# Kernel optimization log

Hardware: AMD Instinct MI355X
Metric: run time of the kernel (lower is better)

Reference implementation:

```python
import jax, jax.numpy as jnp
from jax import lax

D_MODEL = 1024
BATCH = 16
SEQ = 2048
DEPTH = 2

GRID_W = 64
CTX_LEN = 256
EPS = 1e-6
RET_HEADS = 4
RET_DK = 64
RET_DV = 128
RET_CHUNK = 128
RET_DECAY_EXP = (5.0, 7.0, 9.0, 11.0)
RET_ROPE_BASE = 10000.0
POOL_GROUPS = 4
POOL_GW = 128
POOL_WINDOWS = (2, 4, 8, 16)
ATT_HEADS = 8
ATT_KV_HEADS = 2
ATT_HD = 64
ATT_WINDOW = 128
ATT_BLOCK = 128
ROPE_BASE = 10000.0
MLP_HIDDEN = 4 * D_MODEL
N_BRANCH = 3

RET_QK_W = RET_HEADS * RET_DK
RET_V_W = RET_HEADS * RET_DV
ATT_Q_W = ATT_HEADS * ATT_HD
ATT_KV_W = ATT_KV_HEADS * ATT_HD
POOL_W = POOL_GROUPS * POOL_GW
CTX_SIDE_SIZES = (RET_QK_W, RET_V_W, ATT_KV_W, ATT_KV_W)
QUERY_SIDE_SIZES = (RET_QK_W, RET_V_W, ATT_Q_W, POOL_W, N_BRANCH * D_MODEL)
IN_SIZES = CTX_SIDE_SIZES + QUERY_SIDE_SIZES
CTX_SIDE_COLS = sum(CTX_SIDE_SIZES)
IN_COLS = sum(IN_SIZES)


F32 = jnp.float32


def rmsnorm(x, w=None):
    xf = x.astype(F32)
    y = xf * lax.rsqrt(jnp.mean(xf * xf, axis=-1, keepdims=True) + EPS)
    if w is not None:
        y = y * w.astype(F32)
    return y.astype(x.dtype)


def modulate(h, shift, scale):
    return h * (1 + scale) + shift


def split_cols(z, sizes):
    out, start = [], 0
    for s in sizes:
        out.append(z[..., start:start + s])
        start += s
    return out


def heads(t, n):
    return t.reshape(t.shape[0], t.shape[1], n, -1)


def rope(x, pos, base):
    half = x.shape[-1] // 2
    freq = base ** (-jnp.arange(half, dtype=F32) / half)
    ang = pos.astype(F32)[:, None] * freq[None, :]
    cos, sin = jnp.cos(ang)[:, None, :], jnp.sin(ang)[:, None, :]
    x1, x2 = x[..., :half].astype(F32), x[..., half:].astype(F32)
    return jnp.concatenate([x1 * cos - x2 * sin, x1 * sin + x2 * cos], axis=-1).astype(x.dtype)


def axial_rope(x, row, col):
    h = x.shape[-1] // 2
    return jnp.concatenate([rope(x[..., :h], row, ROPE_BASE), rope(x[..., h:], col, ROPE_BASE)], axis=-1)


def retention_scan(q, k, v, log_gamma, r0):
    B, L, H, dk = q.shape
    dv = v.shape[-1]
    C = RET_CHUNK
    n = L // C
    qc = q.reshape(B, n, C, H, dk)
    kc = k.reshape(B, n, C, H, dk)
    vc = v.reshape(B, n, C, H, dv)
    idx = jnp.arange(C, dtype=F32)
    rel = idx[:, None] - idx[None, :]
    decay = jnp.where(rel[None] >= 0, jnp.exp(jnp.maximum(rel, 0.0)[None] * log_gamma[:, None, None]), 0.0).astype(q.dtype)
    scores = jnp.einsum('bnihd,bnjhd->bnhij', qc, kc) * decay
    y_inner = jnp.einsum('bnhij,bnjhe->bnihe', scores, vc)
    zeta = jnp.exp((C - 1 - idx)[:, None] * log_gamma[None, :]).astype(q.dtype)
    u = jnp.einsum('bnjhd,jh,bnjhe->nbhde', kc, zeta, vc)
    chunk_decay = jnp.exp(C * log_gamma).astype(q.dtype)[:, None, None]

    def step(r, u_i):
        return chunk_decay * r + u_i, r

    r_final, r_prev = lax.scan(step, r0, u)
    xi = jnp.exp((idx + 1)[:, None] * log_gamma[None, :]).astype(q.dtype)
    y_cross = jnp.einsum('bnihd,ih,nbhde->bnihe', qc, xi, r_prev)
    return (y_inner + y_cross).reshape(B, L, H, dv), r_final


def retention_final_state(k, v, log_gamma):
    L = k.shape[1]
    w = jnp.exp((L - 1 - jnp.arange(L, dtype=F32))[:, None] * log_gamma[None, :]).astype(k.dtype)
    return jnp.einsum('blhd,lh,blhe->bhde', k, w, v)


def bidir_retention(q, k, v, log_gamma, r0_f, r0_b):
    y_f, r_f = retention_scan(q, k, v, log_gamma[0], r0_f)
    y_b, r_b = retention_scan(q[:, ::-1], k[:, ::-1], v[:, ::-1], log_gamma[1], r0_b)
    return y_f + y_b[:, ::-1], r_f, r_b


def retention_output(y, g):
    B, L = y.shape[:2]
    return jax.nn.silu(g) * rmsnorm(y).reshape(B, L, RET_V_W)


def multiscale_pool(u, w_grp, scale):
    B, L, _ = u.shape
    ug = u.reshape(B, L, POOL_GROUPS, POOL_GW)
    cs = jnp.cumsum(ug.astype(F32), axis=1)
    cs = jnp.concatenate([jnp.zeros_like(cs[:, :1]), cs], axis=1)
    t = jnp.arange(L)
    means = []
    for g, w in enumerate(POOL_WINDOWS):
        lo = jnp.clip(t - w // 2, 0, L)
        hi = jnp.clip(t + w // 2, 0, L)
        csg = cs[:, :, g]
        means.append((csg[:, hi] - csg[:, lo]) / (hi - lo).astype(F32)[:, None])
    pooled = jnp.stack(means, axis=2).astype(u.dtype)
    mixed = jnp.einsum('blgc,gcd->blgd', pooled - ug, w_grp)
    return mixed.reshape(B, L, POOL_W) * scale


def softmax_with_sink(logits, sink):
    lf = logits.astype(F32)
    s = jnp.broadcast_to(sink.astype(F32).reshape(ATT_KV_HEADS, -1, 1, 1), lf.shape[:-1] + (1,))
    p = jax.nn.softmax(jnp.concatenate([lf, s], axis=-1), axis=-1)
    return p[..., :-1]


def context_attention(q, k, v, sink):
    B, L, H, dh = q.shape
    G = H // ATT_KV_HEADS
    qg = q.reshape(B, L, ATT_KV_HEADS, G, dh)
    s = jnp.einsum('bikgd,bjkd->bkgij', qg, k) * dh ** -0.5
    p = softmax_with_sink(s, sink).astype(v.dtype)
    return jnp.einsum('bkgij,bjkd->bikgd', p, v).reshape(B, L, H * dh)


def windowed_attention(q, k, v, kc, vc, sink):
    B, S, H, dh = q.shape
    nb = S // ATT_BLOCK
    G = H // ATT_KV_HEADS
    scale = dh ** -0.5
    qb = q.reshape(B, nb, ATT_BLOCK, ATT_KV_HEADS, G, dh)

    def band(t):
        tb = t.reshape(B, nb, ATT_BLOCK, ATT_KV_HEADS, dh)
        tp = jnp.pad(tb, ((0, 0), (1, 1), (0, 0), (0, 0), (0, 0)))
        return jnp.concatenate([tp[:, :-2], tp[:, 1:-1], tp[:, 2:]], axis=2)

    kb, vb = band(k), band(v)
    blk = jnp.arange(nb)[:, None]
    qpos = blk * ATT_BLOCK + jnp.arange(ATT_BLOCK)[None, :]
    kpos = (blk - 1) * ATT_BLOCK + jnp.arange(3 * ATT_BLOCK)[None, :]
    valid = ((jnp.abs(qpos[:, :, None] - kpos[:, None, :]) <= ATT_WINDOW)
             & (kpos[:, None, :] >= 0) & (kpos[:, None, :] < S))
    s_loc = jnp.einsum('bnikgd,bnjkd->bnkgij', qb, kb) * scale
    s_loc = jnp.where(valid[None, :, None, None], s_loc, -jnp.inf)
    s_ctx = jnp.einsum('bnikgd,bjkd->bnkgij', qb, kc) * scale
    p = softmax_with_sink(jnp.concatenate([s_loc, s_ctx], axis=-1), sink).astype(v.dtype)
    nl = 3 * ATT_BLOCK
    o = (jnp.einsum('bnkgij,bnjkd->bnikgd', p[..., :nl], vb)
         + jnp.einsum('bnkgij,bjkd->bnikgd', p[..., nl:], vc))
    return o.reshape(B, S, H * dh)


def merge_branches(y_ret, y_pool, y_att, gates, w_ret_out, w_pool_out, w_attn_out, w_out):
    g_r, g_p, g_a = split_cols(jax.nn.sigmoid(gates), (D_MODEL,) * N_BRANCH)
    y = g_r * (y_ret @ w_ret_out) + g_p * (y_pool @ w_pool_out) + g_a * (y_att @ w_attn_out)
    return y @ w_out


def sq_relu_mlp(h, w1, w2):
    return jnp.square(jax.nn.relu(h @ w1)) @ w2


def setup_inputs(seed: int = 0) -> dict:
    key = jax.random.key(seed)
    ks = jax.random.split(key, 21)

    def nrm(k, shape, fan_in):
        return jax.random.normal(k, shape, F32) * fan_in ** -0.5

    def near_one(k, shape):
        return 1.0 + 0.02 * jax.random.normal(k, shape, F32)

    return {
        'x': jax.random.normal(ks[0], (BATCH, SEQ, D_MODEL), F32),
        'c': jax.random.normal(ks[1], (BATCH, D_MODEL), F32),
        'ctx': jax.random.normal(ks[2], (BATCH, CTX_LEN, D_MODEL), F32),
        'c_ctx': jax.random.normal(ks[3], (D_MODEL,), F32),
        'norm1_w': near_one(ks[4], (DEPTH, D_MODEL)),
        'norm2_w': near_one(ks[5], (DEPTH, D_MODEL)),
        'ada_w': nrm(ks[6], (DEPTH, D_MODEL, 6 * D_MODEL), D_MODEL),
        'ada_b': 0.02 * jax.random.normal(ks[7], (DEPTH, 6 * D_MODEL), F32),
        'w_in': nrm(ks[8], (DEPTH, D_MODEL, IN_COLS), D_MODEL),
        'ret_decay': jnp.asarray(RET_DECAY_EXP, F32)[None, None, :]
                     + 0.1 * jax.random.normal(ks[9], (DEPTH, 2, RET_HEADS), F32),
        'pool_w': nrm(ks[10], (DEPTH, POOL_GROUPS, POOL_GW, POOL_GW), POOL_GW),
        'pool_scale': near_one(ks[11], (DEPTH, POOL_W)),
        'q_norm_w': near_one(ks[12], (DEPTH, ATT_HD)),
        'k_norm_w': near_one(ks[13], (DEPTH, ATT_HD)),
        'attn_sink': 0.5 * jax.random.normal(ks[14], (DEPTH, ATT_HEADS), F32),
        'w_ret_out': nrm(ks[15], (DEPTH, RET_V_W, D_MODEL), RET_V_W),
        'w_pool_out': nrm(ks[16], (DEPTH, POOL_W, D_MODEL), POOL_W),
        'w_attn_out': nrm(ks[17], (DEPTH, ATT_Q_W, D_MODEL), ATT_Q_W),
        'w_out': nrm(ks[18], (DEPTH, D_MODEL, D_MODEL), D_MODEL),
        'w_mlp1': nrm(ks[19], (DEPTH, D_MODEL, MLP_HIDDEN), D_MODEL),
        'w_mlp2': nrm(ks[20], (DEPTH, MLP_HIDDEN, D_MODEL), MLP_HIDDEN),
    }


def reference(x, c, ctx, c_ctx, norm1_w, norm2_w, ada_w, ada_b, w_in, ret_decay, pool_w, pool_scale,
              q_norm_w, k_norm_w, attn_sink, w_ret_out, w_pool_out, w_attn_out, w_out, w_mlp1, w_mlp2):
    B, S, _ = x.shape
    ROWS = S // GRID_W
    row = jnp.repeat(jnp.arange(ROWS), GRID_W)
    col = jnp.tile(jnp.arange(GRID_W), ROWS)
    seq_pos = jnp.arange(S)
    xc = ctx
    for l in range(DEPTH):
        last = l == DEPTH - 1
        log_gamma = jnp.log1p(-jnp.exp2(-ret_decay[l].astype(F32)))
        mod_x = jax.nn.silu(c) @ ada_w[l] + ada_b[l]
        sh1, sc1, g1, sh2, sc2, g2 = [m[:, None, :] for m in split_cols(mod_x, (D_MODEL,) * 6)]
        mod_c = jax.nn.silu(c_ctx) @ ada_w[l] + ada_b[l]
        csh1, csc1, cg1, csh2, csc2, cg2 = split_cols(mod_c, (D_MODEL,) * 6)

        uc = modulate(rmsnorm(xc, norm1_w[l]), csh1, csc1)
        if last:
            rk_c, rv_c, ak_c, av_c = split_cols(uc @ w_in[l][:, :CTX_SIDE_COLS], CTX_SIDE_SIZES)
        else:
            rk_c, rv_c, ak_c, av_c, rq_c, rg_c, aq_c, pu_c, gt_c = split_cols(uc @ w_in[l], IN_SIZES)
        rk_c = heads(rk_c, RET_HEADS) * RET_DK ** -0.5
        rv_c = heads(rv_c, RET_HEADS)
        ak_c = rmsnorm(heads(ak_c, ATT_KV_HEADS), k_norm_w[l])
        av_c = heads(av_c, ATT_KV_HEADS)
        if last:
            r_f = retention_final_state(rk_c, rv_c, log_gamma[0])
            r_b = retention_final_state(rk_c[:, ::-1], rv_c[:, ::-1], log_gamma[1])
        else:
            zero = jnp.zeros((B, RET_HEADS, RET_DK, RET_DV), rv_c.dtype)
            yr_c, r_f, r_b = bidir_retention(heads(rq_c, RET_HEADS), rk_c, rv_c, log_gamma, zero, zero)
            ya_c = context_attention(rmsnorm(heads(aq_c, ATT_HEADS), q_norm_w[l]), ak_c, av_c, attn_sink[l])
            yp_c = multiscale_pool(pu_c, pool_w[l], pool_scale[l])
            mix_c = merge_branches(retention_output(yr_c, rg_c), yp_c, ya_c, gt_c,
                                   w_ret_out[l], w_pool_out[l], w_attn_out[l], w_out[l])

        ux = modulate(rmsnorm(x, norm1_w[l]), sh1, sc1)
        rk, rv, ak, av, rq, rg, aq, pu, gt = split_cols(ux @ w_in[l], IN_SIZES)
        rq = rope(heads(rq, RET_HEADS), seq_pos, RET_ROPE_BASE)
# ... rest of the reference not shown
```

## Files before the change

kernel.hip:

```cpp
#include <hip/hip_runtime.h>
#include <hip/hip_cooperative_groups.h>
#include <cstdio>
namespace cg = cooperative_groups;

#define DEVI __device__ __forceinline__
#define LAS __attribute__((address_space(3)))
typedef unsigned short bf16_t;
typedef short bf16x8 __attribute__((ext_vector_type(8)));
typedef float f32x4 __attribute__((ext_vector_type(4)));
typedef unsigned u32x4 __attribute__((ext_vector_type(4)));
typedef unsigned u32x2 __attribute__((ext_vector_type(2)));

constexpr int DM = 1024, NB = 16, SEQ = 2048, LCTX = 256, NLAT = NB * SEQ, NCTX = NB * LCTX, RT_ = NLAT + NCTX;
constexpr int ZM = 2816, ZGW = 3072, INC = 5888, HID = 4096;
constexpr int C_RK = 0, C_RV = 256, C_AK = 768, C_AV = 896, C_RQ = 1024, C_RG = 1280, C_AQ = 1792, C_PU = 2304;
constexpr float EPS = 1e-6f;
constexpr int NTHREADS = 512;
constexpr int LDS_BYTES = 131072;
constexpr int LDS_TOTAL = LDS_BYTES + 16;

constexpr size_t OFF_ZG = 0;
constexpr size_t OFF_YB = OFF_ZG + (size_t)RT_ * ZGW * 2;
constexpr size_t OFF_UB = OFF_YB + (size_t)RT_ * 1536 * 2;
constexpr size_t OFF_XC = OFF_UB + (size_t)RT_ * 1024 * 2;
// ... 90 lines not shown
struct EpiMerge {
    static constexpr bool PERM = true;
    const bf16_t* Gt; bf16_t* O;
    DEVI bool keep(const Unit& u) const { return u.pb < 2; }
    DEVI void operator()(f32x4 (&acc)[2][2][4][2], const Unit& u, int wr, int wc, int fr, int fq) const {
        const int row0 = u.pm * BM + wr * 64 + fr, col0 = u.pn * BM + wc * 32 + 8 * fq;
        const bool mid = u.pb < 2;
#pragma unroll
        for (int ai = 0; ai < 2; ++ai) {
            u32x4 ga[4][2], gb[4][2];
#pragma unroll
            for (int m = 0; m < 4; ++m)
#pragma unroll
                for (int bj = 0; bj < 2; ++bj) { const bf16_t* gp = Gt + (size_t)(row0 + ai * HALF + m * 16) * ZGW + u.pb * 1024 + col0 + bj * HALF;
                    ga[m][bj] = *(const u32x4*)gp; gb[m][bj] = mid ? *(const u32x4*)(gp + 1024) : (u32x4){0x3f803f80u, 0x3f803f80u, 0x3f803f80u, 0x3f803f80u}; }
#pragma unroll
            for (int m = 0; m < 4; ++m)
#pragma unroll
                for (int bj = 0; bj < 2; ++bj) {
                    const u32x4 a = ga[m][bj], b = gb[m][bj];
                    float sc[8];
                    sc[0] = bflo(b.x) * __builtin_amdgcn_rcpf(bflo(a.x)); sc[1] = bfhi(b.x) * __builtin_amdgcn_rcpf(bfhi(a.x)); sc[2] = bflo(b.y) * __builtin_amdgcn_rcpf(bflo(a.y)); sc[3] = bfhi(b.y) * __builtin_amdgcn_rcpf(bfhi(a.y));
                    sc[4] = bflo(b.z) * __builtin_amdgcn_rcpf(bflo(a.z)); sc[5] = bfhi(b.z) * __builtin_amdgcn_rcpf(bfhi(a.z)); sc[6] = bflo(b.w) * __builtin_amdgcn_rcpf(bflo(a.w)); sc[7] = bfhi(b.w) * __builtin_amdgcn_rcpf(bfhi(a.w));
                    f32x4 v0 = acc[ai][bj][m][0], v1 = acc[ai][bj][m][1];
#pragma unroll
                    for (int j = 0; j < 4; ++j) { v0[j] *= sc[j]; v1[j] *= sc[4 + j]; }
                    if (mid) { acc[ai][bj][m][0] = v0; acc[ai][bj][m][1] = v1; }
                    else { u32x4 w; w.x = cvt_pk_bf16(v0[0], v0[1]); w.y = cvt_pk_bf16(v0[2], v0[3]); w.z = cvt_pk_bf16(v1[0], v1[1]); w.w = cvt_pk_bf16(v1[2], v1[3]);
                        *(u32x4*)(O + (size_t)(row0 + ai * HALF + m * 16) * DM + col0 + bj * HALF) = w; }
                }
        }
    }
};
struct EpiRes {
    static constexpr bool PERM = false;
    Params p; int l, goff;
    int in_is_stream;
    int emit;
    DEVI bool keep(const Unit&) const { return false; }
    DEVI void operator()(f32x4 (&acc)[2][2][4][2], const Unit& u, int wr, int wc, int fr, int fq) const {
        const int row0 = u.pm * BM + wr * 64 + fr, col0 = u.pn * BM + wc * 32 + 4 * fq;
        const float* gr = modrow(p, l, u.pm * BM) + goff + col0;
        f32x4 gv[2][2];
#pragma unroll
        for (int bj = 0; bj < 2; ++bj)
#pragma unroll
            for (int n = 0; n < 2; ++n) gv[bj][n] = *(const f32x4*)(gr + bj * HALF + n * 16);
        f32x4 av[2][2];
        if (emit) { const int bi = u.pm * BM < NLAT ? (u.pm * BM) >> 11 : 16; const float* ar = (const float*)(p.ws + OFF_A2) + (size_t)(l * 17 + bi) * 1024 + col0;
#pragma unroll
            for (int bj = 0; bj < 2; ++bj)
#pragma unroll
                for (int n = 0; n < 2; ++n) av[bj][n] = *(const f32x4*)(ar + bj * HALF + n * 16); }
        constexpr int DEPTH = 2;
        f32x4 xq[8][2][2];
#define ER_LOAD(GI) do { const int r_ = row0 + ((GI) >> 2) * HALF + ((GI) & 3) * 16; \
            const float* xi_ = (in_is_stream ? (const float*)xrow_out(p, r_) : xrow_in(p, l, r_)) + col0; \
            _Pragma("unroll") for (int bj = 0; bj < 2; ++bj) _Pragma("unroll") for (int n = 0; n < 2; ++n) xq[GI][bj][n] = *(const f32x4*)(xi_ + bj * HALF + n * 16); } while (0)
#pragma unroll
        for (int gi = 0; gi < DEPTH; ++gi) ER_LOAD(gi);
#pragma unroll
        for (int gi = 0; gi < 8; ++gi) {
            if (gi + DEPTH < 8) ER_LOAD(gi + DEPTH);
            const int ai = gi >> 2, m = gi & 3; const int r = row0 + ai * HALF + m * 16; float* xo = xrow_out(p, r) + col0;
            float ssp = 0.f;
#pragma unroll
            for (int bj = 0; bj < 2; ++bj)
#pragma unroll
                for (int n = 0; n < 2; ++n) { const f32x4 xn = xq[gi][bj][n] + gv[bj][n] * acc[ai][bj][m][n]; *(f32x4*)(xo + bj * HALF + n * 16) = xn;
                    if (emit) { ssp += xn[0] * xn[0] + xn[1] * xn[1] + xn[2] * xn[2] + xn[3] * xn[3];
                        const f32x4 ua = xn * av[bj][n]; u32x2 w; w.x = cvt_pk_bf16(ua[0], ua[1]); w.y = cvt_pk_bf16(ua[2], ua[3]);
                        *(u32x2*)((bf16_t*)(p.ws + OFF_U2) + (size_t)r * DM + col0 + bj * HALF + n * 16) = w; } }
            if (emit) { ssp += __shfl_xor(ssp, 16); ssp += __shfl_xor(ssp, 32); if (fq == 0) atomicAdd((float*)(p.ws + OFF_SSQ2) + (size_t)l * RT_ + r, ssp); }
        }
#undef ER_LOAD
    }
};

template <class Epi>
DEVI void gemm_phase(const int wv, LAS unsigned char* lds, const Gemm g, const Order& S, const Epi& E) {
    const int tid = opaque_tid(wv), wid = wv, lane = tid & 63, wr = wid >> 2, wc = wid & 3, fr = lane & 15, fq = lane >> 4;
    const int K = g.K, nt = K / BK;
    unsigned voffA[2], voffB[2];
#pragma unroll
    for (int i = 0; i < 2; ++i) { int R, C; stage_rc(tid * 16 + i * 8192, R, C); const int Rb = Epi::PERM ? ((R & ~31) + perm32(R & 31)) : R;
        voffA[i] = (unsigned)(R * g.lda + C) * 2u; voffB[i] = (unsigned)(Rb * g.ldb + C) * 2u; }
    const size_t kstep = (size_t)(BK * 2);
    const size_t hstepA = (size_t)HALF * g.lda * 2, hstepB = (size_t)HALF * g.ldb * 2;
    const size_t tstepA = 2 * hstepA, tstepB = 2 * hstepB;
    const unsigned ldsw = (unsigned)wid * 1024u;
    const int aoff = lds_byte(wr * 64 + fr, fq * 8), boff = lds_byte(wc * 32 + fr, fq * 8);
#define PG8_SA(b, h) (((b) * 2 + (h)) * HTB)
#define PG8_SB(b, h) ((4 + (b) * 2 + (h)) * HTB)
#define PG8_STAGE(bufoff, gbase, voff) do { _Pragma("unroll") for (int _i = 0; _i < 2; ++_i) \
        __builtin_amdgcn_global_load_lds((const unsigned*)((const char*)(gbase) + (voff)[_i]), (LAS unsigned*)(lds + (bufoff) + ldsw + _i * 8192), 16, 0, 0); } while (0)
#define PG8_LDA(dst, b, h) do { _Pragma("unroll") for (int m = 0; m < 4; ++m) _Pragma("unroll") for (int k = 0; k < 2; ++k) dst[m][k] = *(const LAS bf16x8*)(lds + PG8_SA(b, h) + aoff + m * 2048 + k * 1024); } while (0)
#define PG8_LDB(dst, b, h) do { _Pragma("unroll") for (int n = 0; n < 2; ++n) _Pragma("unroll") for (int k = 0; k < 2; ++k) dst[n][k] = *(const LAS bf16x8*)(lds + PG8_SB(b, h) + boff + n * 2048 + k * 1024); } while (0)
#define PG8_MMA(ai, bj, At, Bt) do { __builtin_amdgcn_s_setprio(1); _Pragma("unroll") for (int m = 0; m < 4; ++m) _Pragma("unroll") for (int n = 0; n < 2; ++n) _Pragma("unroll") for (int k = 0; k < 2; ++k) \
        acc[ai][bj][m][n] = __builtin_amdgcn_mfma_f32_16x16x32_bf16(Bt[n][k], At[m][k], acc[ai][bj][m][n], 0, 0, 0); __builtin_amdgcn_s_setprio(0); } while (0)
#define PG8_WAIT_V(n) asm volatile("s_waitcnt vmcnt(" #n ")" ::: "memory")
#define PG8_WAIT_L(n) asm volatile("s_waitcnt lgkmcnt(" #n ")" ::: "memory")
#define PG8_BAR __builtin_amdgcn_s_barrier()
#define PG8_SCHED __builtin_amdgcn_sched_barrier(0)
    Unit cur, nxt; int ui = 0;
    if (!S.next(0, cur)) return;
    f32x4 acc[2][2][4][2];
#pragma unroll
    for (int a = 0; a < 2; ++a)
#pragma unroll
        for (int b = 0; b < 2; ++b)
#pragma unroll
            for (int m = 0; m < 4; ++m)
#pragma unroll
                for (int n = 0; n < 2; ++n) acc[a][b][m][n] = (f32x4){0.f, 0.f, 0.f, 0.f};
    bf16x8 At[4][2], B0[2][2], B1[2][2];
    const char* cA = (const char*)g.A + (size_t)cur.pb * g.a_bs + (size_t)cur.pm * tstepA; const char* cB = (const char*)g.Bt + (size_t)cur.pb * g.b_bs + (size_t)cur.pn * tstepB;
    PG8_STAGE(PG8_SB(0, 0), cB, voffB); PG8_STAGE(PG8_SA(0, 0), cA, voffA); PG8_STAGE(PG8_SB(0, 1), cB + hstepB, voffB); PG8_STAGE(PG8_SA(0, 1), cA + hstepA, voffA);
    if (wr == 1) PG8_BAR;
    PG8_WAIT_V(4); PG8_BAR;
    PG8_STAGE(PG8_SB(1, 0), cB + kstep, voffB); PG8_STAGE(PG8_SA(1, 0), cA + kstep, voffA); PG8_STAGE(PG8_SB(1, 1), cB + hstepB + kstep, voffB);
    PG8_WAIT_V(6); PG8_BAR;
    for (;;) {
        const bool has_next = S.next(ui + 1, nxt);
        const char* nA = has_next ? (const char*)g.A + (size_t)nxt.pb * g.a_bs + (size_t)nxt.pm * tstepA : cA;
        const char* nB = has_next ? (const char*)g.Bt + (size_t)nxt.pb * g.b_bs + (size_t)nxt.pn * tstepB : cB;
        for (int t = 0; t < nt; t += 2) {
            const bool last = (t == nt - 2);
            const char* a1 = cA + (size_t)(t + 1) * kstep;
// ... 206 lines not shown
#pragma unroll
            for (int ii = 0; ii < 16; ++ii) acc[ii] = 0.f;
            for (int j = 0; j < 128; ++j) { const float wv = ps[j] * wpo[(size_t)j * 1024];
#pragma unroll
                for (int ii = 0; ii < 16; ++ii) acc[ii] += pw[ii * 128 + j] * wv; }
            bf16_t* dst = WB + W_BR + 512 * 1024 + (size_t)(n0 + n) * 512 + g * 128 + ig * 16;
            u32x4 w0, w1;
            w0.x = cvt_pk_bf16(acc[0], acc[1]); w0.y = cvt_pk_bf16(acc[2], acc[3]); w0.z = cvt_pk_bf16(acc[4], acc[5]); w0.w = cvt_pk_bf16(acc[6], acc[7]);
            w1.x = cvt_pk_bf16(acc[8], acc[9]); w1.y = cvt_pk_bf16(acc[10], acc[11]); w1.z = cvt_pk_bf16(acc[12], acc[13]); w1.w = cvt_pk_bf16(acc[14], acc[15]);
            *(u32x4*)dst = w0; *(u32x4*)(dst + 8) = w1;
        }
    }
}

DEVI void ph_norm(const int wv, const Params& p, int l, int which  , int nrows) {
    const int tid = opaque_tid(wv); const int lane = tid & 63, wave = wv;
    const float* nw = p.in[which ? 5 : 4] + l * 1024;
    const int shoff = which ? 3072 : 0, scoff = which ? 4096 : 1024;
    bf16_t* U = (bf16_t*)(p.ws + OFF_UB);
    const int stride = gridDim.x * 8;
    for (int row0 = blockIdx.x * 8 + wave; row0 < nrows; row0 += 2 * stride) {
        f32x4 v[2][4]; float ss[2];
#pragma unroll
        for (int q = 0; q < 2; ++q) { const int row = row0 + q * stride; ss[q] = 0.f;
            if (row < nrows) { const float* x = which ? (const float*)xrow_out(p, row) : xrow_in(p, l, row);
#pragma unroll
                for (int i = 0; i < 4; ++i) v[q][i] = *(const f32x4*)(x + i * 256 + lane * 4); }
            else {
#pragma unroll
                for (int i = 0; i < 4; ++i) v[q][i] = (f32x4){0.f, 0.f, 0.f, 0.f}; } }
#pragma unroll
        for (int q = 0; q < 2; ++q) {
#pragma unroll
            for (int i = 0; i < 4; ++i) ss[q] += v[q][i][0] * v[q][i][0] + v[q][i][1] * v[q][i][1] + v[q][i][2] * v[q][i][2] + v[q][i][3] * v[q][i][3];
            ss[q] = wsum(ss[q]); }
#pragma unroll
        for (int q = 0; q < 2; ++q) { const int row = row0 + q * stride;
            if (row < nrows) { const float* md = modrow(p, l, row); const float rstd = rsqrtf(ss[q] * (1.0f / 1024.0f) + EPS);
#pragma unroll
                for (int i = 0; i < 4; ++i) { const int c = i * 256 + lane * 4;
                    const f32x4 w = *(const f32x4*)(nw + c), sc = *(const f32x4*)(md + scoff + c), sh = *(const f32x4*)(md + shoff + c);
                    const f32x4 o = v[q][i] * rstd * w * (1.0f + sc) + sh;
                    u32x2 pk; pk.x = cvt_pk_bf16(o[0], o[1]); pk.y = cvt_pk_bf16(o[2], o[3]);
                    *(u32x2*)(U + (size_t)row * 1024 + c) = pk; } } }
    }
}

DEVI void unpack8(const u32x4 w, float (&v)[8]) { v[0] = bflo(w.x); v[1] = bfhi(w.x); v[2] = bflo(w.y); v[3] = bfhi(w.y); v[4] = bflo(w.z); v[5] = bfhi(w.z); v[6] = bflo(w.w); v[7] = bfhi(w.w); }
DEVI void ph_prep(const int wv, const Params& p, int l, int nrows_pool, unsigned char* lds_raw) {
    const int tid = opaque_tid(wv); const int lane = tid & 63;
    bf16_t* Z = (bf16_t*)(p.ws + OFF_ZG); bf16_t* YB = (bf16_t*)(p.ws + OFF_YB);
    const float* RTf = (const float*)(p.ws + OFF_RT); const float* ATf = (const float*)(p.ws + OFF_AT);
    const int sub = lane & 7, hslot = lane >> 3, d0 = sub * 8;
    constexpr int NINST = RT_ * 18;
    for (int base = (blockIdx.x * 8 + wv) * 32; base < NINST; base += gridDim.x * 8 * 32) {
        u32x4 w[4]; int rowv[4], hhv[4], colv[4];
#pragma unroll
        for (int u = 0; u < 4; ++u) { const int hi = base + u * 8 + hslot; const int row = hi / 18, hh = hi - row * 18; rowv[u] = row; hhv[u] = hh;
            colv[u] = (hh < 4 ? C_RK + hh * 64 : hh < 8 ? C_RQ + (hh - 4) * 64 : hh < 10 ? C_AK + (hh - 8) * 64 : C_AQ + (hh - 10) * 64) + d0;
            w[u] = *(const u32x4*)(Z + (size_t)row * ZM + colv[u]); }
#pragma unroll
        for (int u = 0; u < 4; ++u) {
            const int row = rowv[u], hh = hhv[u]; const bool lat = row < NLAT; const int pos = row & 2047;
            float v[8]; unpack8(w[u], v);
            if (hh >= 8) {
                float ss = 0.f;
#pragma unroll
                for (int e = 0; e < 8; ++e) ss += v[e] * v[e];
                ss += __shfl_xor(ss, 1); ss += __shfl_xor(ss, 2); ss += __shfl_xor(ss, 4);
                const float rstd = rsqrtf(ss * (1.0f / 64.0f) + EPS) * (hh >= 10 ? 0.125f * 1.4426950408889634f : 1.0f);
                const float* wp = p.in[hh < 10 ? 13 : 12] + l * 64 + d0;
                const f32x4 w0 = *(const f32x4*)wp, w1 = *(const f32x4*)(wp + 4);
#pragma unroll
                for (int e = 0; e < 4; ++e) { v[e] *= rstd * w0[e]; v[4 + e] *= rstd * w1[e]; }
                if (lat) { const int pp = (sub & 4) ? (pos & 63) : (pos >> 6); const float* cp = ATf + (size_t)(pp * 16 + (d0 & 15)) * 2; const bool up = (sub & 2) != 0;
#pragma unroll
                    for (int e = 0; e < 8; ++e) { const float o = __shfl_xor(v[e], 2); const float cc = cp[2 * e], sn = cp[2 * e + 1]; v[e] = up ? o * sn + v[e] * cc : v[e] * cc - o * sn; } }
            } else {
                if (lat) { const float* cp = RTf + (size_t)(pos * 32 + (d0 & 31)) * 2; const bool up = (sub & 4) != 0;
#pragma unroll
                    for (int e = 0; e < 8; ++e) { const float o = __shfl_xor(v[e], 4); const float cc = cp[2 * e], sn = cp[2 * e + 1]; v[e] = up ? o * sn + v[e] * cc : v[e] * cc - o * sn; } }
                if (hh < 4) {
#pragma unroll
                    for (int e = 0; e < 8; ++e) v[e] *= 0.125f; }
            }
            u32x4 o; o.x = cvt_pk_bf16(v[0], v[1]); o.y = cvt_pk_bf16(v[2], v[3]); o.z = cvt_pk_bf16(v[4], v[5]); o.w = cvt_pk_bf16(v[6], v[7]);
            *(u32x4*)(Z + (size_t)row * ZM + colv[u]) = o;
        }
    }
    LAS unsigned char* slab = (LAS unsigned char*)lds_raw;
    for (int it = blockIdx.x; it < nrows_pool / 64; it += gridDim.x) {
        const int r0 = it * 64; int sbase, L;
        if (r0 < NLAT) { sbase = r0 & ~2047; L = 2048; } else { sbase = NLAT + ((r0 - NLAT) & ~255); L = 256; }
        const int t0 = r0 - sbase, lo_row = max(t0 - 8, 0), hi_row = min(t0 + 72, L), nchunks = (hi_row - lo_row) * 64;
        __syncthreads();
        for (int e = tid; e < nchunks; e += NTHREADS) { const int rr = e >> 6, cch = e & 63; *(LAS u32x4*)(slab + rr * 1024 + cch * 16) = *(const u32x4*)(Z + (size_t)(sbase + lo_row + rr) * ZM + C_PU + cch * 8); }
        __syncthreads();
#pragma unroll 2
        for (int o = tid; o < 4096; o += NTHREADS) {
            const int rr = o >> 6, cch = o & 63, hw = 1 << (cch >> 4), t = t0 + rr, lo = max(t - hw, 0), hi = min(t + hw, L);
            float sacc[8];
#pragma unroll
            for (int j = 0; j < 8; ++j) sacc[j] = 0.f;
            for (int tt = lo; tt < hi; ++tt) { float v[8]; unpack8(*(const LAS u32x4*)(slab + (tt - lo_row) * 1024 + cch * 16), v);
#pragma unroll
                for (int j = 0; j < 8; ++j) sacc[j] += v[j]; }
            float own[8]; unpack8(*(const LAS u32x4*)(slab + (t - lo_row) * 1024 + cch * 16), own);
            const float inv = 1.0f / (float)(hi - lo);
            u32x4 ow; ow.x = cvt_pk_bf16(sacc[0] * inv - own[0], sacc[1] * inv - own[1]); ow.y = cvt_pk_bf16(sacc[2] * inv - own[2], sacc[3] * inv - own[3]);
            ow.z = cvt_pk_bf16(sacc[4] * inv - own[4], sacc[5] * inv - own[5]); ow.w = cvt_pk_bf16(sacc[6] * inv - own[6], sacc[7] * inv - own[7]);
            *(u32x4*)(YB + (size_t)(sbase + t) * 1536 + 512 + cch * 8) = ow;
        }
    }
    __syncthreads();
}

#define MFMA16(X, Y, ACC) __builtin_amdgcn_mfma_f32_16x16x32_bf16((X), (Y), (ACC), 0, 0, 0)
DEVI bf16x8 mk_frag(unsigned a, unsigned b, unsigned c, unsigned d) { u32x4 w; w.x = a; w.y = b; w.z = c; w.w = d; return __builtin_bit_cast(bf16x8, w); }
typedef short s16x4 __attribute__((ext_vector_type(4)));
DEVI bf16x8 tr_frag(LAS unsigned char* tile, int rs, int rowA, int rowB, int n0, int fr) {
    const s16x4 a = __builtin_amdgcn_ds_read_tr16_b64_v4i16((LAS s16x4*)(tile + (rowA + (fr >> 2)) * rs + n0 * 2 + 8 * (fr & 3)));
    const s16x4 b = __builtin_amdgcn_ds_read_tr16_b64_v4i16((LAS s16x4*)(tile + (rowB + (fr >> 2)) * rs + n0 * 2 + 8 * (fr & 3)));
    return __builtin_shufflevector(a, b, 0, 1, 2, 3, 4, 5, 6, 7);
}
DEVI void lds_put8_t(LAS unsigned char* base, int rowstride, int r0, int j, const u32x4 w) {
    *(LAS unsigned short*)(base + (r0 + 0) * rowstride + 2 * j) = (unsigned short)(w.x & 0xffffu); *(LAS unsigned short*)(base + (r0 + 1) * rowstride + 2 * j) = (unsigned short)(w.x >> 16);
    *(LAS unsigned short*)(base + (r0 + 2) * rowstride + 2 * j) = (unsigned short)(w.y & 0xffffu); *(LAS unsigned short*)(base + (r0 + 3) * rowstride + 2 * j) = (unsigned short)(w.y >> 16);
    *(LAS unsigned short*)(base + (r0 + 4) * rowstride + 2 * j) = (unsigned short)(w.z & 0xffffu); *(LAS unsigned short*)(base + (r0 + 5) * rowstride + 2 * j) = (unsigned short)(w.z >> 16);
    *(LAS unsigned short*)(base + (r0 + 6) * rowstride + 2 * j) = (unsigned short)(w.w & 0xffffu); *(LAS unsigned short*)(base + (r0 + 7) * rowstride + 2 * j) = (unsigned short)(w.w >> 16);
}

DEVI void ph_attn(const int wv, const Params& p, int l, unsigned char* lds_raw, int it_lo = 0) {
    const int tid = opaque_tid(wv), lane = tid & 63, wave = wv, fr = lane & 15, fq = lane >> 4;
    LAS unsigned char* Kl = (LAS unsigned char*)lds_raw;
    LAS unsigned char* Vl = Kl + 18432;
    const bf16_t* Z = (const bf16_t*)(p.ws + OFF_ZG); bf16_t* YB = (bf16_t*)(p.ws + OFF_YB);
    const int nitems = 1024 + (l == 0 ? 128 : 0);
    for (int it = blockIdx.x + it_lo; it < nitems; it += gridDim.x) {
        int b, n, kvh, hp, qrow0; const bool isl = it < 1024;
        if (isl) { b = it >> 6; n = (it >> 2) & 15; kvh = (it >> 1) & 1; hp = it & 1; qrow0 = b * 2048 + n * 128; }
        else { const int i2 = it - 1024; b = i2 >> 3; n = (i2 >> 2) & 1; kvh = (i2 >> 1) & 1; hp = i2 & 1; qrow0 = NLAT + b * 256 + n * 128; }
        const int hq0 = kvh * 4 + hp * 2;
        const int ii = wave * 16 + fr;
        bf16x8 Qf[2][2];
#pragma unroll
        for (int g = 0; g < 2; ++g)
#pragma unroll
            for (int ks = 0; ks < 2; ++ks) Qf[g][ks] = *(const bf16x8*)(Z + (size_t)(qrow0 + ii) * ZM + C_AQ + (hq0 + g) * 64 + ks * 32 + fq * 8);
        float mrun[2], lrun[2]; f32x4 O[2][4];
#pragma unroll
        for (int g = 0; g < 2; ++g) { mrun[g] = p.in[14][l * 8 + hq0 + g] * 1.4426950408889634f; lrun[g] = fq == 0 ? 1.0f : 0.0f;
#pragma unroll
            for (int dt = 0; dt < 4; ++dt) O[g][dt] = (f32x4){0.f, 0.f, 0.f, 0.f}; }
        int t = isl ? (n > 0 ? 0 : 1) : 3;
        u32x4 pk[2], pv[2];
        { const int krow0 = t < 3 ? b * 2048 + (n - 1 + t) * 128 : NLAT + b * 256 + (t - 3) * 128;
#pragma unroll
          for (int rep = 0; rep < 2; ++rep) { const int pi = tid + 512 * rep;
              pk[rep] = *(const u32x4*)(Z + (size_t)(krow0 + (pi >> 3)) * ZM + C_AK + kvh * 64 + (pi & 7) * 8);
              pv[rep] = *(const u32x4*)(Z + (size_t)(krow0 + (pi >> 3)) * ZM + C_AV + kvh * 64 + (pi & 7) * 8); } }
        while (t < 5) {
            const int tn = (isl && t == 1 && n == 15) ? 3 : t + 1;
            const int msgn = t == 0 ? 1 : (t == 2 ? -1 : 0);
            const int dbase = 4 * fq - ii;
            __syncthreads();
#pragma unroll
            for (int rep = 0; rep < 2; ++rep) { const int pi = tid + 512 * rep;
                *(LAS u32x4*)(Kl + (pi >> 3) * 144 + (pi & 7) * 16) = pk[rep];
                *(LAS u32x4*)(Vl + (pi >> 3) * 144 + (pi & 7) * 16) = pv[rep]; }
            __syncthreads();
            if (tn < 5) { const int krow0 = tn < 3 ? b * 2048 + (n - 1 + tn) * 128 : NLAT + b * 256 + (tn - 3) * 128;
#pragma unroll
                for (int rep = 0; rep < 2; ++rep) { const int pi = tid + 512 * rep;
                    pk[rep] = *(const u32x4*)(Z + (size_t)(krow0 + (pi >> 3)) * ZM + C_AK + kvh * 64 + (pi & 7) * 8);
                    pv[rep] = *(const u32x4*)(Z + (size_t)(krow0 + (pi >> 3)) * ZM + C_AV + kvh * 64 + (pi & 7) * 8); } }
            const int jlo = msgn > 0 ? wave : 0, jhi = msgn < 0 ? wave : 7;
            f32x4 sc[2][8];
#pragma unroll
            for (int jt = 0; jt < 8; ++jt) {
                if (jt < jlo || jt > jhi) { sc[0][jt] = (f32x4){-INFINITY, -INFINITY, -INFINITY, -INFINITY}; sc[1][jt] = sc[0][jt]; continue; }
                sc[0][jt] = (f32x4){0.f, 0.f, 0.f, 0.f}; sc[1][jt] = (f32x4){0.f, 0.f, 0.f, 0.f};
#pragma unroll
                for (int ks = 0; ks < 2; ++ks) { const bf16x8 kf = *(const LAS bf16x8*)(Kl + (jt * 16 + fr) * 144 + ks * 64 + fq * 16);
                    sc[0][jt] = MFMA16(kf, Qf[0][ks], sc[0][jt]); sc[1][jt] = MFMA16(kf, Qf[1][ks], sc[1][jt]); } }
#pragma unroll
            for (int g = 0; g < 2; ++g) {
                float mx = mrun[g];
                if (msgn != 0) {
#pragma unroll
                    for (int jt = 0; jt < 8; ++jt)
#pragma unroll
                        for (int i = 0; i < 4; ++i) { const int d = msgn * (dbase + jt * 16 + i); sc[g][jt][i] = d >= 0 ? sc[g][jt][i] : -INFINITY; }
                }
#pragma unroll
                for (int jt = 0; jt < 8; ++jt) { mx = fmaxf(fmaxf(mx, sc[g][jt][0]), sc[g][jt][1]); mx = fmaxf(fmaxf(mx, sc[g][jt][2]), sc[g][jt][3]); }
                mx = fmaxf(mx, __shfl_xor(mx, 16)); mx = fmaxf(mx, __shfl_xor(mx, 32));
                const float alpha = __builtin_amdgcn_exp2f(mrun[g] - mx); mrun[g] = mx;
                float ps = 0.f;
#pragma unroll
                for (int jt = 0; jt < 8; ++jt)
#pragma unroll
// ... 58 lines not shown
            __syncthreads();
            if (n + 1 < 17) { const int n1 = n + 1; const int cid1 = dir == 0 ? n1 : (n1 < 2 ? 1 - n1 : 19 - n1);
                const int row01 = cid1 < 2 ? NLAT + b * 256 + cid1 * 128 : b * 2048 + (cid1 - 2) * 128;
#pragma unroll
                for (int rep = 0; rep < 2; ++rep) { const int jr = j0 + 64 * rep;
                    kwr[rep] = *(const u32x4*)(Z + (size_t)(row01 + jr) * ZM + C_RK + h * 64 + g80 * 8);
                    vwr[rep] = *(const u32x4*)(Z + (size_t)(row01 + jr) * ZM + C_RV + h * 128 + half * 64 + g80 * 8); } }
#pragma unroll
            for (int tt = 0; tt < 2; ++tt) { const int t = wave * 2 + tt, dkt = t >> 2, dvt = t & 3;
                f32x4 u = (f32x4){0.f, 0.f, 0.f, 0.f};
#pragma unroll
                for (int ks = 0; ks < 4; ++ks) { const bf16x8 xf = tr_frag(Kt, 144, ks * 32 + 8 * fq, ks * 32 + 8 * fq + 4, dkt * 16, fr), yf = tr_frag(Vt, 144, ks * 32 + 8 * fq, ks * 32 + 8 * fq + 4, dvt * 16, fr); u = MFMA16(xf, yf, u); }
                R[tt] = R[tt] * gC + u; }
        }
        __syncthreads();
    }
}

DEVI void ph_ret_out(const int wv, const Params& p, int l, unsigned char* lds_raw) {
    const int tid = opaque_tid(wv), lane = tid & 63, wave = wv, fr = lane & 15, fq = lane >> 4;
    LAS unsigned char* Kl = (LAS unsigned char*)lds_raw;
    LAS unsigned char* Ql = Kl + 18432;
    LAS unsigned char* Vt = Ql + 18432;
    LAS unsigned char* Rl = Vt + 36864;
    const bf16_t* Z = (const bf16_t*)(p.ws + OFF_ZG); const bf16_t* RS = (const bf16_t*)(p.ws + OFF_RS); bf16_t* YB = (bf16_t*)(p.ws + OFF_YB);
    const int nch = l == 0 ? 18 : 16, nitems = 64 * nch;
    u32x4 pk[2], pq[2], pr[4], pvv[4];
#define RO_LOAD(IT) do { const int bh_ = (IT) / nch, ci_ = (IT) - bh_ * nch, b_ = bh_ >> 2, h_ = bh_ & 3, cid_ = l == 0 ? ci_ : ci_ + 2; \
        const int row0_ = cid_ < 2 ? NLAT + b_ * 256 + cid_ * 128 : b_ * 2048 + (cid_ - 2) * 128; \
        _Pragma("unroll") for (int rep = 0; rep < 2; ++rep) { const int pi = tid + 512 * rep, r = pi >> 3, g8 = pi & 7; \
            pk[rep] = *(const u32x4*)(Z + (size_t)(row0_ + r) * ZM + C_RK + h_ * 64 + g8 * 8); pq[rep] = *(const u32x4*)(Z + (size_t)(row0_ + r) * ZM + C_RQ + h_ * 64 + g8 * 8); } \
        _Pragma("unroll") for (int rep = 0; rep < 4; ++rep) { const int pi = tid + 512 * rep; \
            pr[rep] = *(const u32x4*)(RS + ((size_t)(bh_ * 18 + cid_) * 128 + (pi >> 4)) * 128 + (pi & 15) * 8); \
            pvv[rep] = *(const u32x4*)(Z + (size_t)(row0_ + (pi >> 4)) * ZM + C_RV + h_ * 128 + (pi & 15) * 8); } } while (0)
    if ((int)blockIdx.x < nitems) RO_LOAD((int)blockIdx.x);
    for (int it = blockIdx.x; it < nitems; it += gridDim.x) {
        const int bh = it / nch, ci = it - bh * nch, b = bh >> 2, h = bh & 3, cid = l == 0 ? ci : ci + 2;
        const int row0 = cid < 2 ? NLAT + b * 256 + cid * 128 : b * 2048 + (cid - 2) * 128;
        const float lgf = log1pf(-exp2f(-p.in[9][(l * 2 + 0) * 4 + h])) * 1.4426950408889634f, lgb = log1pf(-exp2f(-p.in[9][(l * 2 + 1) * 4 + h])) * 1.4426950408889634f;
        __syncthreads();
#pragma unroll
        for (int rep = 0; rep < 2; ++rep) { const int pi = tid + 512 * rep, r = pi >> 3, g8 = pi & 7;
            *(LAS u32x4*)(Kl + r * 144 + g8 * 16) = pk[rep]; *(LAS u32x4*)(Ql + r * 144 + g8 * 16) = pq[rep]; }
#pragma unroll
        for (int rep = 0; rep < 4; ++rep) { const int pi = tid + 512 * rep;
            *(LAS u32x4*)(Rl + (pi >> 4) * 272 + (pi & 15) * 16) = pr[rep];
            *(LAS u32x4*)(Vt + (pi >> 4) * 288 + (pi & 15) * 16) = pvv[rep]; }
        __syncthreads();
        if (it + (int)gridDim.x < nitems) RO_LOAD(it + (int)gridDim.x);
        const int ii = wave * 16 + fr;
        bf16x8 Qf[2];
#pragma unroll
        for (int ks = 0; ks < 2; ++ks) Qf[ks] = *(const LAS bf16x8*)(Ql + ii * 144 + ks * 64 + fq * 16);
        f32x4 sc[8];
#pragma unroll
        for (int jt = 0; jt < 8; ++jt) { sc[jt] = (f32x4){0.f, 0.f, 0.f, 0.f};
#pragma unroll
            for (int ks = 0; ks < 2; ++ks) { const bf16x8 kf = *(const LAS bf16x8*)(Kl + (jt * 16 + fr) * 144 + ks * 64 + fq * 16); sc[jt] = MFMA16(kf, Qf[ks], sc[jt]); } }
#pragma unroll
        for (int jt = 0; jt < 8; ++jt)
#pragma unroll
            for (int i = 0; i < 4; ++i) { const int d = ii - (jt * 16 + 4 * fq + i); const float f = __builtin_amdgcn_exp2f(d > 0 ? (float)d * lgf : (float)(-d) * lgb); sc[jt][i] *= (d == 0 ? 2.0f : f); }
        f32x4 Y[8];
#pragma unroll
        for (int dt = 0; dt < 8; ++dt) Y[dt] = (f32x4){0.f, 0.f, 0.f, 0.f};
#pragma unroll
        for (int sI = 0; sI < 4; ++sI) {
            const bf16x8 pf = mk_frag(cvt_pk_bf16(sc[2 * sI][0], sc[2 * sI][1]), cvt_pk_bf16(sc[2 * sI][2], sc[2 * sI][3]), cvt_pk_bf16(sc[2 * sI + 1][0], sc[2 * sI + 1][1]), cvt_pk_bf16(sc[2 * sI + 1][2], sc[2 * sI + 1][3]));
#pragma unroll
            for (int dt = 0; dt < 8; ++dt) {
                Y[dt] = MFMA16(tr_frag(Vt, 288, (2 * sI) * 16 + 4 * fq, (2 * sI + 1) * 16 + 4 * fq, dt * 16, fr), pf, Y[dt]); }
        }
        u32x2 gwv[8];
#pragma unroll
        for (int dt = 0; dt < 8; ++dt) gwv[dt] = *(const u32x2*)(Z + (size_t)(row0 + ii) * ZM + C_RG + h * 128 + dt * 16 + 4 * fq);
        const float xf = __builtin_amdgcn_exp2f((float)(ii + 1) * lgf), xb = __builtin_amdgcn_exp2f((float)(128 - ii) * lgb);
#pragma unroll
        for (int ks = 0; ks < 4; ++ks) {
            const u32x4 qw = __builtin_bit_cast(u32x4, Qf[ks & 1]); const float xs = ks < 2 ? xf : xb;
            const bf16x8 qs = mk_frag(cvt_pk_bf16(bflo(qw.x) * xs, bfhi(qw.x) * xs), cvt_pk_bf16(bflo(qw.y) * xs, bfhi(qw.y) * xs), cvt_pk_bf16(bflo(qw.z) * xs, bfhi(qw.z) * xs), cvt_pk_bf16(bflo(qw.w) * xs, bfhi(qw.w) * xs));
#pragma unroll
            for (int dt = 0; dt < 8; ++dt) { const bf16x8 rf = *(const LAS bf16x8*)(Rl + (dt * 16 + fr) * 272 + ks * 64 + fq * 16); Y[dt] = MFMA16(rf, qs, Y[dt]); }
        }
        float ss = 0.f;
#pragma unroll
        for (int dt = 0; dt < 8; ++dt) ss += Y[dt][0] * Y[dt][0] + Y[dt][1] * Y[dt][1] + Y[dt][2] * Y[dt][2] + Y[dt][3] * Y[dt][3];
        ss += __shfl_xor(ss, 16); ss += __shfl_xor(ss, 32);
        const float rstd = rsqrtf(ss * (1.0f / 128.0f) + EPS);
#pragma unroll
        for (int dt = 0; dt < 8; ++dt) {
            const u32x2 gw = gwv[dt];
            const float g0 = bflo(gw.x), g1 = bfhi(gw.x), g2 = bflo(gw.y), g3 = bfhi(gw.y);
            u32x2 w; w.x = cvt_pk_bf16(g0 * sigmoidf_(g0) * Y[dt][0] * rstd, g1 * sigmoidf_(g1) * Y[dt][1] * rstd); w.y = cvt_pk_bf16(g2 * sigmoidf_(g2) * Y[dt][2] * rstd, g3 * sigmoidf_(g3) * Y[dt][3] * rstd);
            *(u32x2*)(YB + (size_t)(row0 + ii) * 1536 + h * 128 + dt * 16 + 4 * fq) = w; }
    }
#undef RO_LOAD
    __syncthreads();
}

#ifndef ATT_MFMA
#define ATT_MFMA 1
#endif
#ifndef RET_MFMA
#define RET_MFMA 1
#endif
constexpr int NPL = 10;
// ... 75 lines not shown
```

Before: 3.653 ms.

## Fuse query QK-norm and rotary into attention and retention consumers; simplify epilogue prefetch

The prep phase now handles only the key heads (6 of 18 per row) and skips the query heads. Query RMSNorm, scaling and axial rotary are applied in registers inside the windowed attention kernel, and retention query rotary inside the retention kernel. This removes a read-modify-write pass over the query columns of Z, at the cost of recomputing the query transform wherever a query tile is loaded. The residual GEMM epilogue also replaces its software-pipelined row prefetch with batched loads of two row groups at a time, which may lower register pressure.

```diff
diff --git a/kernel.hip b/kernel.hip
--- a/kernel.hip
+++ b/kernel.hip
@@ -166,28 +166,29 @@
             for (int bj = 0; bj < 2; ++bj)
 #pragma unroll
                 for (int n = 0; n < 2; ++n) av[bj][n] = *(const f32x4*)(ar + bj * HALF + n * 16); }
-        constexpr int DEPTH = 2;
-        f32x4 xq[8][2][2];
-#define ER_LOAD(GI) do { const int r_ = row0 + ((GI) >> 2) * HALF + ((GI) & 3) * 16; \
-            const float* xi_ = (in_is_stream ? (const float*)xrow_out(p, r_) : xrow_in(p, l, r_)) + col0; \
-            _Pragma("unroll") for (int bj = 0; bj < 2; ++bj) _Pragma("unroll") for (int n = 0; n < 2; ++n) xq[GI][bj][n] = *(const f32x4*)(xi_ + bj * HALF + n * 16); } while (0)
-#pragma unroll
-        for (int gi = 0; gi < DEPTH; ++gi) ER_LOAD(gi);
-#pragma unroll
-        for (int gi = 0; gi < 8; ++gi) {
-            if (gi + DEPTH < 8) ER_LOAD(gi + DEPTH);
-            const int ai = gi >> 2, m = gi & 3; const int r = row0 + ai * HALF + m * 16; float* xo = xrow_out(p, r) + col0;
-            float ssp = 0.f;
-#pragma unroll
-            for (int bj = 0; bj < 2; ++bj)
-#pragma unroll
-                for (int n = 0; n < 2; ++n) { const f32x4 xn = xq[gi][bj][n] + gv[bj][n] * acc[ai][bj][m][n]; *(f32x4*)(xo + bj * HALF + n * 16) = xn;
-                    if (emit) { ssp += xn[0] * xn[0] + xn[1] * xn[1] + xn[2] * xn[2] + xn[3] * xn[3];
-                        const f32x4 ua = xn * av[bj][n]; u32x2 w; w.x = cvt_pk_bf16(ua[0], ua[1]); w.y = cvt_pk_bf16(ua[2], ua[3]);
-                        *(u32x2*)((bf16_t*)(p.ws + OFF_U2) + (size_t)r * DM + col0 + bj * HALF + n * 16) = w; } }
-            if (emit) { ssp += __shfl_xor(ssp, 16); ssp += __shfl_xor(ssp, 32); if (fq == 0) atomicAdd((float*)(p.ws + OFF_SSQ2) + (size_t)l * RT_ + r, ssp); }
-        }
-#undef ER_LOAD
+#pragma unroll
+        for (int am = 0; am < 4; ++am) {
+            const int ai = am >> 1, mb = (am & 1) * 2;
+            f32x4 xv[2][2][2];
+#pragma unroll
+            for (int mm = 0; mm < 2; ++mm) { const int r = row0 + ai * HALF + (mb + mm) * 16;
+                const float* xi = (in_is_stream ? (const float*)xrow_out(p, r) : xrow_in(p, l, r)) + col0;
+#pragma unroll
+                for (int bj = 0; bj < 2; ++bj)
+#pragma unroll
+                    for (int n = 0; n < 2; ++n) xv[mm][bj][n] = *(const f32x4*)(xi + bj * HALF + n * 16); }
+#pragma unroll
+            for (int mm = 0; mm < 2; ++mm) { const int m = mb + mm; const int r = row0 + ai * HALF + m * 16; float* xo = xrow_out(p, r) + col0;
+                float ssp = 0.f;
+#pragma unroll
+                for (int bj = 0; bj < 2; ++bj)
+#pragma unroll
+                    for (int n = 0; n < 2; ++n) { const f32x4 xn = xv[mm][bj][n] + gv[bj][n] * acc[ai][bj][m][n]; *(f32x4*)(xo + bj * HALF + n * 16) = xn;
+                        if (emit) { ssp += xn[0] * xn[0] + xn[1] * xn[1] + xn[2] * xn[2] + xn[3] * xn[3];
+                            const f32x4 ua = xn * av[bj][n]; u32x2 w; w.x = cvt_pk_bf16(ua[0], ua[1]); w.y = cvt_pk_bf16(ua[2], ua[3]);
+                            *(u32x2*)((bf16_t*)(p.ws + OFF_U2) + (size_t)r * DM + col0 + bj * HALF + n * 16) = w; } }
+                if (emit) { ssp += __shfl_xor(ssp, 16); ssp += __shfl_xor(ssp, 32); if (fq == 0) atomicAdd((float*)(p.ws + OFF_SSQ2) + (size_t)l * RT_ + r, ssp); } }
+        }
     }
 };
 
@@ -500,11 +501,11 @@
     bf16_t* Z = (bf16_t*)(p.ws + OFF_ZG); bf16_t* YB = (bf16_t*)(p.ws + OFF_YB);
     const float* RTf = (const float*)(p.ws + OFF_RT); const float* ATf = (const float*)(p.ws + OFF_AT);
     const int sub = lane & 7, hslot = lane >> 3, d0 = sub * 8;
-    constexpr int NINST = RT_ * 18;
+    constexpr int NINST = RT_ * 6;
     for (int base = (blockIdx.x * 8 + wv) * 32; base < NINST; base += gridDim.x * 8 * 32) {
         u32x4 w[4]; int rowv[4], hhv[4], colv[4];
 #pragma unroll
-        for (int u = 0; u < 4; ++u) { const int hi = base + u * 8 + hslot; const int row = hi / 18, hh = hi - row * 18; rowv[u] = row; hhv[u] = hh;
+        for (int u = 0; u < 4; ++u) { const int hi = base + u * 8 + hslot; const int row = hi / 6, h6 = hi - row * 6, hh = h6 < 4 ? h6 : h6 + 4; rowv[u] = row; hhv[u] = hh;
             colv[u] = (hh < 4 ? C_RK + hh * 64 : hh < 8 ? C_RQ + (hh - 4) * 64 : hh < 10 ? C_AK + (hh - 8) * 64 : C_AQ + (hh - 10) * 64) + d0;
             w[u] = *(const u32x4*)(Z + (size_t)row * ZM + colv[u]); }
 #pragma unroll
@@ -595,6 +596,35 @@
         for (int g = 0; g < 2; ++g)
 #pragma unroll
             for (int ks = 0; ks < 2; ++ks) Qf[g][ks] = *(const bf16x8*)(Z + (size_t)(qrow0 + ii) * ZM + C_AQ + (hq0 + g) * 64 + ks * 32 + fq * 8);
+        {
+            const int qpos = (qrow0 + ii) & 2047; const bool up = (fq & 2) != 0;
+            float ssq[2]; float qv[2][2][8];
+#pragma unroll
+            for (int g = 0; g < 2; ++g) { ssq[g] = 0.f;
+#pragma unroll
+                for (int ks = 0; ks < 2; ++ks) { unpack8(__builtin_bit_cast(u32x4, Qf[g][ks]), qv[g][ks]);
+#pragma unroll
+                    for (int e = 0; e < 8; ++e) ssq[g] += qv[g][ks][e] * qv[g][ks][e]; }
+                ssq[g] += __shfl_xor(ssq[g], 16); ssq[g] += __shfl_xor(ssq[g], 32);
+                ssq[g] = rsqrtf(ssq[g] * (1.0f / 64.0f) + EPS) * (0.125f * 1.4426950408889634f); }
+#pragma unroll
+            for (int ks = 0; ks < 2; ++ks) {
+                const float* wp = p.in[12] + l * 64 + ks * 32 + fq * 8;
+                const f32x4 w0 = *(const f32x4*)wp, w1 = *(const f32x4*)(wp + 4);
+                const float* cp = (const float*)(p.ws + OFF_AT) + (size_t)((ks ? (qpos & 63) : (qpos >> 6)) * 16 + (fq & 1) * 8) * 2;
+                f32x4 cs[4];
+                if (isl) {
+#pragma unroll
+                    for (int q4 = 0; q4 < 4; ++q4) cs[q4] = *(const f32x4*)(cp + 4 * q4); }
+#pragma unroll
+                for (int g = 0; g < 2; ++g) {
+#pragma unroll
+                    for (int e = 0; e < 8; ++e) { float v = qv[g][ks][e] * ssq[g] * (e < 4 ? w0[e & 3] : w1[e & 3]);
+                        if (isl) { const float o = __shfl_xor(v, 32); const float cc = cs[e >> 1][(e & 1) * 2], sn = cs[e >> 1][(e & 1) * 2 + 1]; v = up ? o * sn + v * cc : v * cc - o * sn; }
+                        qv[g][ks][e] = v; }
+                    Qf[g][ks] = mk_frag(cvt_pk_bf16(qv[g][ks][0], qv[g][ks][1]), cvt_pk_bf16(qv[g][ks][2], qv[g][ks][3]), cvt_pk_bf16(qv[g][ks][4], qv[g][ks][5]), cvt_pk_bf16(qv[g][ks][6], qv[g][ks][7])); }
+            }
+        }
         float mrun[2], lrun[2]; f32x4 O[2][4];
 #pragma unroll
         for (int g = 0; g < 2; ++g) { mrun[g] = p.in[14][l * 8 + hq0 + g] * 1.4426950408889634f; lrun[g] = fq == 0 ? 1.0f : 0.0f;
@@ -759,6 +789,17 @@
         bf16x8 Qf[2];
 #pragma unroll
         for (int ks = 0; ks < 2; ++ks) Qf[ks] = *(const LAS bf16x8*)(Ql + ii * 144 + ks * 64 + fq * 16);
+        if (cid >= 2) {
+            const float* cp = (const float*)(p.ws + OFF_RT) + (size_t)(((row0 + ii) & 2047) * 32 + fq * 8) * 2;
+            float x1[8], x2[8]; unpack8(__builtin_bit_cast(u32x4, Qf[0]), x1); unpack8(__builtin_bit_cast(u32x4, Qf[1]), x2);
+            float y1[8], y2[8];
+#pragma unroll
+            for (int q4 = 0; q4 < 4; ++q4) { const f32x4 cs = *(const f32x4*)(cp + 4 * q4);
+                y1[2 * q4] = x1[2 * q4] * cs[0] - x2[2 * q4] * cs[1]; y2[2 * q4] = x1[2 * q4] * cs[1] + x2[2 * q4] * cs[0];
+                y1[2 * q4 + 1] = x1[2 * q4 + 1] * cs[2] - x2[2 * q4 + 1] * cs[3]; y2[2 * q4 + 1] = x1[2 * q4 + 1] * cs[3] + x2[2 * q4 + 1] * cs[2]; }
+            Qf[0] = mk_frag(cvt_pk_bf16(y1[0], y1[1]), cvt_pk_bf16(y1[2], y1[3]), cvt_pk_bf16(y1[4], y1[5]), cvt_pk_bf16(y1[6], y1[7]));
+            Qf[1] = mk_frag(cvt_pk_bf16(y2[0], y2[1]), cvt_pk_bf16(y2[2], y2[3]), cvt_pk_bf16(y2[4], y2[5]), cvt_pk_bf16(y2[6], y2[7]));
+        }
         f32x4 sc[8];
 #pragma unroll
         for (int jt = 0; jt < 8; ++jt) { sc[jt] = (f32x4){0.f, 0.f, 0.f, 0.f};
```

After: 3.637 ms. Within noise of the previous version (-0.4%).
